# Performance work log

Hardware: AMD Instinct MI355X
Metric: run time of the kernel (lower is better)

The kernel has to match this reference:

```python
"""One inference step of a 1-layer hybrid decoder trunk: parallel head groups (stick-breaking attention + gated linear attention) with adaLN conditioning, a squared-ReLU MLP and a final RMSNorm.

Inputs:
  x_prompt (BATCH, SEQ, D_MODEL), x_sample (DEC_BATCH, DEC_SEQ, D_MODEL)
  c_prompt (BATCH, D_MODEL), c_sample (DEC_BATCH, D_MODEL)  per-sequence conditioning
  cache_k, cache_v (DEPTH, N_PHYS, PAGE_SIZE, SB_HEADS, SB_HEAD_DIM)  paged stick-breaking K/V pool
  state_gla (DEPTH, DEC_BATCH, GLA_HEADS, GLA_KEY_DIM, GLA_VAL_DIM)  GLA recurrent state
  page_table (DEC_BATCH, N_PAGES) int32, N_PAGES = PAST_LEN // PAGE_SIZE
  weights (leading DEPTH axis per layer)
Returns the tuple:
  y_prompt (BATCH, SEQ, D_MODEL)
  y_sample (DEC_BATCH, DEC_SEQ, D_MODEL)
  k_prompt, v_prompt (DEPTH, BATCH, SEQ, SB_HEADS, SB_HEAD_DIM)   new K/V rows, positions 0..SEQ-1
  state_gla_prompt (DEPTH, BATCH, GLA_HEADS, GLA_KEY_DIM, GLA_VAL_DIM)   GLA state after SEQ tokens
  k_sample, v_sample (DEPTH, DEC_BATCH, DEC_SEQ, SB_HEADS, SB_HEAD_DIM)   new K/V rows, positions PAST_LEN..
  state_gla_sample (DEPTH, DEC_BATCH, GLA_HEADS, GLA_KEY_DIM, GLA_VAL_DIM)   GLA state after the new tokens
"""
import jax, jax.numpy as jnp
from jax import lax

D_MODEL = 1024
BATCH = 2
SEQ = 8192
DEPTH = 1
DEC_BATCH = 32
DEC_SEQ = 8
PAST_LEN = 8192
PAGE_SIZE = 128

SB_HEADS = 8
SB_HEAD_DIM = 64
SB_WIDTH = SB_HEADS * SB_HEAD_DIM
SB_BLOCK = 128
SB_BIAS_INIT = -6.0
GLA_HEADS = 4
GLA_KEY_DIM = 64
GLA_VAL_DIM = 128
GLA_QK_WIDTH = GLA_HEADS * GLA_KEY_DIM
GLA_V_WIDTH = GLA_HEADS * GLA_VAL_DIM
GLA_GATE_RANK = 16
GLA_GATE_TEMP = 16.0
GLA_CHUNK = 16
MIX_WIDTH = SB_WIDTH + GLA_V_WIDTH
D_FF = 4 * D_MODEL
NORM_EPS = 1e-6
IN_SPLITS = (SB_WIDTH, SB_WIDTH, SB_WIDTH, GLA_QK_WIDTH, GLA_QK_WIDTH, GLA_V_WIDTH, GLA_V_WIDTH, GLA_GATE_RANK)
IN_WIDTH = 3 * SB_WIDTH + 2 * GLA_QK_WIDTH + 2 * GLA_V_WIDTH + GLA_GATE_RANK


def rms_norm(x, gain):
    xf = x.astype(jnp.float32)
    y = xf * lax.rsqrt(jnp.mean(xf * xf, axis=-1, keepdims=True) + NORM_EPS)
    return (y * gain.astype(jnp.float32)).astype(x.dtype)


def split_columns(p):
    parts, start = [], 0
    for w in IN_SPLITS:
        parts.append(p[..., start:start + w])
        start += w
    return parts


def sb_block(q, k, v, q_pos, k_pos, bias):
    z = (jnp.einsum("bqhd,bkhd->bhqk", q, k).astype(jnp.float32) * (SB_HEAD_DIM ** -0.5)
         + bias.astype(jnp.float32)[None, :, None, None])
    causal = (k_pos[None, :] < q_pos[:, None])[None, None]
    log_stay = jnp.where(causal, jax.nn.log_sigmoid(-z), 0.0)
    log_after = lax.cumsum(log_stay, axis=3, reverse=True) - log_stay
    w = jnp.where(causal, jnp.exp(jax.nn.log_sigmoid(z) + log_after), 0.0)
    return jnp.einsum("bhqk,bkhd->bqhd", w.astype(v.dtype), v)


def stick_breaking_attention(q, k, v, q_offset, bias):
    B, Tq, H, Dh = q.shape
    Tk = k.shape[1]
    blk = SB_BLOCK if Tq % SB_BLOCK == 0 else Tq
    n = Tq // blk
    k_pos = jnp.arange(Tk, dtype=jnp.int32)
    q_pos = (q_offset + jnp.arange(Tq, dtype=jnp.int32)).reshape(n, blk)
    qb = q.reshape(B, n, blk, H, Dh).transpose(1, 0, 2, 3, 4)
    ob = lax.map(lambda a: sb_block(a[0], k, v, a[1], k_pos, bias), (qb, q_pos))
    return ob.transpose(1, 0, 2, 3, 4).reshape(B, Tq, H, Dh)


def gla_chunked(q, k, v, log_a, s0):
    B, T, H, DK = q.shape
    DV = v.shape[-1]
    C = GLA_CHUNK if T % GLA_CHUNK == 0 else T
    n = T // C

    def blocks(t):
        return t.astype(jnp.float32).reshape(B, n, C, H, t.shape[-1]).transpose(0, 3, 1, 2, 4)

    qc = blocks(q) * (DK ** -0.5)
    kc, vc, ac = blocks(k), blocks(v), blocks(log_a)
    b = jnp.cumsum(ac, axis=3)
    b_end = b[:, :, :, -1:, :]
    q_dec = qc * jnp.exp(b)
    k_inv = kc * jnp.exp(-b)
    tri = jnp.tril(jnp.ones((C, C), dtype=bool))
    scores = jnp.where(tri, jnp.einsum("bhncd,bhnsd->bhncs", q_dec, k_inv), 0.0)
    o_intra = jnp.einsum("bhncs,bhnsv->bhncv", scores, vc)
    ds = jnp.einsum("bhncd,bhncv->nbhdv", kc * jnp.exp(b_end - b), vc)
    decay = jnp.exp(b_end[:, :, :, 0, :]).transpose(2, 0, 1, 3)

    def step(s, inp):
        dec, d = inp
        return dec[..., None] * s + d, s

    s_final, s_start = lax.scan(step, s0.astype(jnp.float32), (decay, ds))
    o_inter = jnp.einsum("bhncd,nbhdv->bhncv", q_dec, s_start)
    o = (o_intra + o_inter).transpose(0, 2, 3, 1, 4).reshape(B, T, H, DV)
    return o.astype(v.dtype), s_final


def hybrid_layer(x, c, k_past, v_past, gla_s0, q_offset, w_ada, b_ada, g_mix, w_in, b_sb,
                 w_gla_gate, b_gla_gate, g_gla_out, w_out, g_ffn, w_up, w_down):
    B, T, _ = x.shape
    mod = jax.nn.silu(c) @ w_ada + b_ada
    sh1, sc1, ga1, sh2, sc2, ga2 = [m[:, None, :] for m in jnp.split(mod, 6, axis=-1)]
    h = rms_norm(x, g_mix) * (1.0 + sc1) + sh1
    q_sb, k_sb, v_sb, q_g, k_g, v_g, r_g, a_low = split_columns(h @ w_in)
    q_sb = q_sb.reshape(B, T, SB_HEADS, SB_HEAD_DIM)
    k_sb = k_sb.reshape(B, T, SB_HEADS, SB_HEAD_DIM)
    v_sb = v_sb.reshape(B, T, SB_HEADS, SB_HEAD_DIM)
    k_all = k_sb if k_past is None else jnp.concatenate([k_past, k_sb], axis=1)
    v_all = v_sb if v_past is None else jnp.concatenate([v_past, v_sb], axis=1)
    o_sb = stick_breaking_attention(q_sb, k_all, v_all, q_offset, b_sb).reshape(B, T, SB_WIDTH)
    log_a = jax.nn.log_sigmoid((a_low @ w_gla_gate + b_gla_gate).astype(jnp.float32)) / GLA_GATE_TEMP
    o_g, s_new = gla_chunked(q_g.reshape(B, T, GLA_HEADS, GLA_KEY_DIM),
                             k_g.reshape(B, T, GLA_HEADS, GLA_KEY_DIM),
                             v_g.reshape(B, T, GLA_HEADS, GLA_VAL_DIM),
                             log_a.reshape(B, T, GLA_HEADS, GLA_KEY_DIM), gla_s0)
    o_g = rms_norm(o_g, g_gla_out).reshape(B, T, GLA_V_WIDTH) * jax.nn.silu(r_g)
    x = x + ga1 * (jnp.concatenate([o_sb, o_g], axis=-1) @ w_out)
    h2 = rms_norm(x, g_ffn) * (1.0 + sc2) + sh2
    x = x + ga2 * (jnp.square(jax.nn.relu(h2 @ w_up)) @ w_down)
    return x, k_sb, v_sb, s_new


def setup_inputs(seed: int = 0) -> dict:
    key = jax.random.key(seed)
    ks = jax.random.split(key, 24)
    n_pages = PAST_LEN // PAGE_SIZE
    n_used = DEC_BATCH * n_pages
    n_phys = n_used + max(1, n_used // 4)
    f32 = jnp.float32
    nrm = lambda k, s, sc: jax.random.normal(k, s, f32) * sc
    perm = jax.random.permutation(ks[7], n_phys)[:n_used].astype(jnp.int32)
    return {
        "x_prompt": nrm(ks[0], (BATCH, SEQ, D_MODEL), 1.0),
        "x_sample": nrm(ks[1], (DEC_BATCH, DEC_SEQ, D_MODEL), 1.0),
        "c_prompt": nrm(ks[2], (BATCH, D_MODEL), 1.0),
        "c_sample": nrm(ks[3], (DEC_BATCH, D_MODEL), 1.0),
        "cache_k": nrm(ks[4], (DEPTH, n_phys, PAGE_SIZE, SB_HEADS, SB_HEAD_DIM), 1.0),
        "cache_v": nrm(ks[5], (DEPTH, n_phys, PAGE_SIZE, SB_HEADS, SB_HEAD_DIM), 1.0),
        "state_gla": nrm(ks[6], (DEPTH, DEC_BATCH, GLA_HEADS, GLA_KEY_DIM, GLA_VAL_DIM), 0.3),
        "page_table": perm.reshape(DEC_BATCH, n_pages),
        "w_ada": nrm(ks[8], (DEPTH, D_MODEL, 6 * D_MODEL), 0.5 * D_MODEL ** -0.5),
        "b_ada": nrm(ks[9], (DEPTH, 6 * D_MODEL), 0.01),
        "g_mix": 1.0 + nrm(ks[10], (DEPTH, D_MODEL), 0.02),
        "w_in": nrm(ks[11], (DEPTH, D_MODEL, IN_WIDTH), D_MODEL ** -0.5),
        "b_sb": SB_BIAS_INIT + nrm(ks[20], (DEPTH, SB_HEADS), 0.5),
        "w_gla_gate": nrm(ks[12], (DEPTH, GLA_GATE_RANK, GLA_QK_WIDTH), GLA_GATE_RANK ** -0.5),
        "b_gla_gate": nrm(ks[13], (DEPTH, GLA_QK_WIDTH), 0.01),
        "g_gla_out": 1.0 + nrm(ks[14], (DEPTH, GLA_VAL_DIM), 0.02),
        "w_out": nrm(ks[15], (DEPTH, MIX_WIDTH, D_MODEL), MIX_WIDTH ** -0.5),
        "g_ffn": 1.0 + nrm(ks[16], (DEPTH, D_MODEL), 0.02),
        "w_up": nrm(ks[17], (DEPTH, D_MODEL, D_FF), D_MODEL ** -0.5),
        "w_down": nrm(ks[18], (DEPTH, D_FF, D_MODEL), D_FF ** -0.5),
        "g_final": 1.0 + nrm(ks[19], (D_MODEL,), 0.02),
    }


def reference(x_prompt, x_sample, c_prompt, c_sample, cache_k, cache_v, state_gla, page_table,
              w_ada, b_ada, g_mix, w_in, b_sb, w_gla_gate, b_gla_gate, g_gla_out, w_out,
              g_ffn, w_up, w_down, g_final):
    n_dec = x_sample.shape[0]
    past_len = page_table.shape[1] * cache_k.shape[2]
    xp, xs = x_prompt, x_sample
    kp_l, vp_l, sp_l, ks_l, vs_l, ss_l = [], [], [], [], [], []
    for l in range(DEPTH):
        wl = (w_ada[l], b_ada[l], g_mix[l], w_in[l], b_sb[l], w_gla_gate[l], b_gla_gate[l],
              g_gla_out[l], w_out[l], g_ffn[l], w_up[l], w_down[l])
        s0 = jnp.zeros((xp.shape[0], GLA_HEADS, GLA_KEY_DIM, GLA_VAL_DIM), jnp.float32)
        xp, kp, vp, sp = hybrid_layer(xp, c_prompt, None, None, s0, 0, *wl)
        k_past = cache_k[l][page_table].reshape(n_dec, past_len, SB_HEADS, SB_HEAD_DIM)
        v_past = cache_v[l][page_table].reshape(n_dec, past_len, SB_HEADS, SB_HEAD_DIM)
        xs, kn, vn, sn = hybrid_layer(xs, c_sample, k_past, v_past, state_gla[l], past_len, *wl)
        kp_l.append(kp); vp_l.append(vp); sp_l.append(sp)
        ks_l.append(kn); vs_l.append(vn); ss_l.append(sn)
    y_prompt = rms_norm(xp, g_final)
    y_sample = rms_norm(xs, g_final)
    return (y_prompt, y_sample, jnp.stack(kp_l), jnp.stack(vp_l), jnp.stack(sp_l),
            jnp.stack(ks_l), jnp.stack(vs_l), jnp.stack(ss_l))
```

## Files before the change

kernel.hip:

```cpp
#include <hip/hip_runtime.h>
#include <hip/hip_bf16.h>
#include <cstdio>
#include <cstdint>
namespace pg8 {
#define PG8_LAS __attribute__((address_space(3)))
typedef unsigned short bf16_t;
typedef short bf16x8 __attribute__((ext_vector_type(8)));
typedef float f32x4 __attribute__((ext_vector_type(4)));
typedef unsigned u32x4 __attribute__((ext_vector_type(4)));
constexpr int BM = 256, BK = 64, HALF = 128, HTB = HALF * BK * 2  , STAGE_BYTES = 8 * HTB, NXCD = 8, WGM = 8;

__host__ __device__ __forceinline__ int lds_byte(int r, int c) { const int st = (r >> 4) * 2 + (c >> 5), rr = r & 15, cc = c & 31, ob = rr * 64 + cc * 2; return st * 1024 + (ob ^ (((ob >> 9) & 1) << 5)); }
__host__ __device__ __forceinline__ void stage_rc(int b, int& R, int& C) { const int st = b / 1024, sb = b % 1024, swz = sb ^ (((sb >> 9) & 1) << 5); R = (st >> 1) * 16 + swz / 64; C = (st & 1) * 32 + (swz % 64) / 2; }
__host__ __device__ __forceinline__ int perm32(int rho) { const int n = rho >> 4, i = rho & 15; return 8 * (i >> 2) + 4 * n + (i & 3); }

struct Unit { int pm, pn; };
struct Gemm { const bf16_t* A; const bf16_t* Bt; int M, N, K; };

struct StaticOrder {
    int nM, nN, nwg, G, c;
    __host__ __device__ void init(int M, int N, int G_, int c_) { nM = M / BM; nN = N / BM; nwg = nM * nN; G = G_; c = c_; }
    __host__ __device__ bool next(int i, Unit& u) const {
        const long L = (long)i * G + c; if (L >= nwg) return false;
        int wgid = (int)L; { const int q = nwg / NXCD, r = nwg % NXCD, xcd = wgid % NXCD, off = wgid / NXCD; wgid = (xcd < r ? xcd * (q + 1) : r * (q + 1) + (xcd - r) * q) + off; }
// ... 411 lines not shown
}
__device__ __forceinline__ void qk(f32x16&c0,f32x16&c1,lds_cptr kp,const bf16x8*qr,const f32x16&bv){
  bf16x8 kf[8];
  #pragma unroll
  for(int d0=0;d0<4;++d0){ kf[2*d0]=*(const __attribute__((address_space(3))) bf16x8*)(kp+d0*2048); kf[2*d0+1]=*(const __attribute__((address_space(3))) bf16x8*)(kp+d0*2048+512); }
  c0=SBA_MFMA(kf[0],qr[0],bv); c1=SBA_MFMA(kf[1],qr[0],bv);
  #pragma unroll
  for(int d0=1;d0<4;++d0){ c0=SBA_MFMA(kf[2*d0],qr[d0],c0); c1=SBA_MFMA(kf[2*d0+1],qr[d0],c1); }
}
__device__ __forceinline__ void attn_unit(int b,int h,int qb,const bf16*Q,const bf16*__restrict__ K,const bf16*__restrict__ V,bf16*O,char*shm,float bias2){
  int tid_=threadIdx.x; asm volatile("":"+v"(tid_)); const int tid=tid_,lane=tid&63,r32=lane&31,hi=lane>>5; const int wid=__builtin_amdgcn_readfirstlane(tid>>6);
  const long rowbase=(long)b*SEQ; const int q0=qb*QB;
  const bf16*Qw=Q+(rowbase+q0+wid*QBLK)*DM+h*D;
  const bf16*Kh=K+rowbase*DM+h*D,*Vh=V+rowbase*DM+h*D;
  const unsigned lds0=(unsigned)(uintptr_t)shm;
  const bf16*ksrc=Kh+(long)lane*DM+wid*8;
  const bf16*vsrc=Vh+(long)(16*(wid&3)+(lane>>2))*DM+(wid>>2)*32+(lane&3)*8;
  const unsigned kdst=lds0+LDS_K+wid*1024, vdst=lds0+LDS_V+wid*1024;
  const int NT=(q0+QB)/KVBLK;
  #define DMA8_K(s_,slot_) do{ const long t_=(long)(NT-1-(s_))*KVBLK*DM; glds16(ksrc+t_,(unsigned)__builtin_amdgcn_readfirstlane(kdst+(slot_)*SLOTB)); }while(0)
  #define DMA8_V(s_,slot_) do{ const long t_=(long)(NT-1-(s_))*KVBLK*DM; glds16(vsrc+t_,(unsigned)__builtin_amdgcn_readfirstlane(vdst+(slot_)*SLOTB)); }while(0)
  bf16x8 qr[4];
  #pragma unroll
  for(int d0=0;d0<4;++d0)qr[d0]=*reinterpret_cast<const bf16x8*>(&Qw[(long)r32*DM+d0*16+hi*8]);
  DMA8_K(0,0);
  DMA8_K(1,1); DMA8_V(0,0);
  DMA8_K(2,2); DMA8_V(1,1);
  const int kperm=16*((r32>>2)&1)+(r32&3)+4*(r32>>3);
  const lds_cptr shm3=(lds_cptr)shm; const lds_cptr kp0=shm3+LDS_K+hi*1024+kperm*16; const lds_cptr vp0=shm3+LDS_V+((lane>>4)&1)*32+(lane&3)*8+(16*hi+((lane&15)>>2))*64;
  f32x16 o[2];o[0]=f32x16{};o[1]=f32x16{}; f32x16 bv;
  #pragma unroll
  for(int r=0;r<16;++r)bv[r]=bias2;
  asm volatile("":"+v"(bv));
  float carry=1.f; const int qrel=wid*QBLK+r32;
  f32x16 a0,a1,b0,b1;
  asm volatile("s_waitcnt vmcnt(4) lgkmcnt(0)\n\ts_barrier":::"memory");
  qk(a0,a1,kp0,qr,bv);
  int ks1=1,vs0=0;
  #define STEP8(C0,C1,N0,N1,st_) do{ const int st=(st_); \
    if(st+2<NT) asm volatile("s_waitcnt vmcnt(2) lgkmcnt(0)\n\ts_barrier":::"memory"); else if(st+2==NT) asm volatile("s_waitcnt vmcnt(1) lgkmcnt(0)\n\ts_barrier":::"memory"); else asm volatile("s_waitcnt vmcnt(0) lgkmcnt(0)\n\ts_barrier":::"memory"); \
    { const int kfree=(ks1==0)?2:ks1-1; const int vfree=(vs0==0)?2:vs0-1; if(st+3<NT) DMA8_K(st+3,kfree); if(st+2<NT) DMA8_V(st+2,vfree); } \
    if(st+1<NT) qk(N0,N1,kp0+ks1*SLOTB,qr,bv); \
    __builtin_amdgcn_sched_barrier(0); \
    if(st<4) weights<true>(C0,C1,carry,hi,qrel-64*(3-st)-16*hi); else weights<false>(C0,C1,carry,hi,0); \
    pv(o,vp0+vs0*SLOTB,C0,C1); \
    ks1=(ks1==2)?0:ks1+1; vs0=(vs0==2)?0:vs0+1; }while(0)
  for(int it=0;it<NT;it+=2){ STEP8(a0,a1,b0,b1,it); STEP8(b0,b1,a0,a1,it+1); }
  #undef STEP8
  #undef DMA8_K
  #undef DMA8_V
  bf16*Ow=O+(rowbase+q0+wid*QBLK)*OP+h*D;
  { bf16*stg=(bf16*)(shm+LDS_OST)+wid*2048;
    #pragma unroll
    for(int r=0;r<16;++r){const int orow=sba::crow(r,hi);
      #pragma unroll
      for(int d0=0;d0<2;++d0)stg[orow*64+d0*32+r32]=__float2bfloat16(o[d0][r]);}
    asm volatile("s_waitcnt lgkmcnt(0)":::"memory");
    #pragma unroll
    for(int i=0;i<4;++i){const int row=i*8+(lane>>3),ch=lane&7; const u32x4 v=*(const u32x4*)(stg+row*64+ch*8); *(u32x4*)(Ow+(long)row*OP+ch*8)=v;} }
  asm volatile("s_waitcnt vmcnt(0) lgkmcnt(0)\n\ts_barrier":::"memory");
}
}
namespace sbd {
using sba::bf16x8; using sba::f32x16; using sba::u32x4; using sba::bf16; using sba::crow; using sba::cvtpk_s;
typedef float f32x4 __attribute__((ext_vector_type(4)));
#define RLXA __ATOMIC_RELAXED, __HIP_MEMORY_SCOPE_AGENT
template<bool NEWK> __device__ __forceinline__ void weights32(f32x16&c,float&carry,int hi,int q){
  #pragma unroll
  for(int r=0;r<16;++r){ float e=__builtin_amdgcn_exp2f(c[r]);
    if(NEWK){ const int kv=crow(r,hi); if(kv>=8||kv>=q)e=0.f; }
    c[r]=1.f+e; }
  float P2[4],P3[4],T[4],Tl[4],Th[4],off[4];
  #pragma unroll
  for(int k=0;k<4;++k){ P2[k]=c[4*k]*c[4*k+1]; P3[k]=P2[k]*c[4*k+2]; T[k]=__builtin_amdgcn_rcpf(P3[k]*c[4*k+3]); }
  #pragma unroll
  for(int k=0;k<4;++k){ auto s=__builtin_amdgcn_permlane32_swap(__float_as_uint(T[k]),__float_as_uint(T[k]),false,false); Tl[k]=__uint_as_float(s[0]); Th[k]=__uint_as_float(s[1]); }
  float E=carry;
  #pragma unroll
  for(int k=3;k>=0;--k){ off[k]=hi?E:E*Th[k]; E=E*(Tl[k]*Th[k]); }
  carry=E;
  #pragma unroll
  for(int k=0;k<4;++k){ const float g=T[k]*off[k], R1=c[4*k]*g, R2=P2[k]*g, R3=P3[k]*g; c[4*k]=R1-g; c[4*k+1]=R2-R1; c[4*k+2]=R3-R2; c[4*k+3]=off[k]-R3; }
}
struct Raw { f32x4 k[8]; float v[32]; };
typedef unsigned u32x2v __attribute__((ext_vector_type(2)));
__device__ __forceinline__ void load_tile(Raw&R,__amdgpu_buffer_rsrc_t rk,__amdgpu_buffer_rsrc_t rv,unsigned ub,int kvo,int vvo){
  #pragma unroll
  for(int i=0;i<8;++i) R.k[i]=__builtin_bit_cast(f32x4,__builtin_amdgcn_raw_buffer_load_b128(rk,kvo,(int)(ub+(unsigned)i*8192u),2));
  #pragma unroll
  for(int ks=0;ks<2;++ks)
    #pragma unroll
    for(int j=0;j<8;++j){ const unsigned so=ub+(unsigned)(16*ks+8*(j>>2)+(j&3))*2048u;
      #pragma unroll
      for(int d0=0;d0<2;++d0) R.v[(d0*2+ks)*8+j]=__uint_as_float(__builtin_amdgcn_raw_buffer_load_b32(rv,vvo+128*d0,(int)so,2)); }
}
struct Frag { bf16x8 k[4]; bf16x8 v[4]; };
__device__ __forceinline__ void cvt_tile(Frag&F,const Raw&R,__attribute__((address_space(3))) char*kl,int kwo,int kro){
  #pragma unroll
  for(int i=0;i<8;++i){ u32x2v p; p[0]=cvtpk_s(R.k[i][0],R.k[i][1]); p[1]=cvtpk_s(R.k[i][2],R.k[i][3]); *(__attribute__((address_space(3))) u32x2v*)(kl+kwo+i*576)=p; }
  #pragma unroll
  for(int i=0;i<4;++i){ u32x4 p;
    #pragma unroll
    for(int j=0;j<4;++j) p[j]=cvtpk_s(R.v[8*i+2*j],R.v[8*i+2*j+1]);
    F.v[i]=__builtin_bit_cast(bf16x8,p); }
  #pragma unroll
  for(int d0=0;d0<4;++d0) F.k[d0]=*(const __attribute__((address_space(3))) bf16x8*)(kl+kro+32*d0);
}
template<bool NEWK> __device__ __forceinline__ void tile_step(const Frag&F,const bf16x8*qr,const float bias2,f32x16*o,float&carry,int hi,int q){
  f32x16 c;
  #pragma unroll
  for(int r=0;r<16;++r)c[r]=bias2;
  #pragma unroll
  for(int d0=0;d0<4;++d0) c=SBA_MFMA(F.k[d0],qr[d0],c);
  weights32<NEWK>(c,carry,hi,q);
  u32x4 pw[2];
  #pragma unroll
  for(int k=0;k<2;++k)
    #pragma unroll
    for(int j=0;j<4;++j) pw[k][j]=cvtpk_s(c[8*k+2*j],c[8*k+2*j+1]);
  #pragma unroll
  for(int d0=0;d0<2;++d0)
    #pragma unroll
    for(int ks=0;ks<2;++ks) o[d0]=SBA_MFMA(__builtin_bit_cast(bf16x8,pw[ks]),F.v[d0*2+ks],o[d0]);
}
__device__ __forceinline__ void decode_wave(int smp,int j,int h,const float*cache_k,const float*cache_v,const int*page_table,const bf16*Q,const bf16*Kn,const bf16*Vn,const float*b_sb,
                                            float*part,float*rtot,unsigned*cnt,bf16*MIX,__attribute__((address_space(3))) char*kl){
  int tid_=threadIdx.x; asm volatile("":"+v"(tid_)); const int lane=tid_&63,r32=lane&31,hi=lane>>5;
  const float bias2=b_sb[h]*1.4426950408889634f;
  const long srow=16384+8*smp;
  bf16x8 qr[4];
  #pragma unroll
  for(int d0=0;d0<4;++d0){ bf16x8 z={0,0,0,0,0,0,0,0}; if(r32<8) z=*reinterpret_cast<const bf16x8*>(Q+(srow+r32)*512+h*64+d0*16+hi*8); qr[d0]=z; }
  f32x16 o[2]; o[0]=f32x16{}; o[1]=f32x16{}; float carry=1.f;
  if(j==7){
    Frag F;
    #pragma unroll
    for(int d0=0;d0<4;++d0){ bf16x8 z={0,0,0,0,0,0,0,0}; if(r32<8) z=*reinterpret_cast<const bf16x8*>(Kn+(srow+r32)*512+h*64+d0*16+hi*8); F.k[d0]=z; }
    #pragma unroll
    for(int d0=0;d0<2;++d0){
      bf16x8 z={0,0,0,0,0,0,0,0};
      #pragma unroll
      for(int jj=0;jj<4;++jj) z[jj]=*reinterpret_cast<const short*>(Vn+(srow+4*hi+jj)*512+h*64+32*d0+r32);
      F.v[d0*2]=z; F.v[d0*2+1]=(bf16x8){0,0,0,0,0,0,0,0}; }
    tile_step<true>(F,qr,bias2,o,carry,hi,r32);
  }
  const int*pt=page_table+smp*64+8*j;
  Raw R; Frag F;
  const int kvo=(lane>>4)*2048+(lane&15)*16, vvo=(4*hi*512+r32)*4;
  const int kwo=(lane>>4)*144+(lane&15)*8, kro=r32*144+16*hi;
  const __amdgpu_buffer_rsrc_t rk=__builtin_amdgcn_make_buffer_rsrc((void*)cache_k,0,671088640,0x00020000), rv=__builtin_amdgcn_make_buffer_rsrc((void*)cache_v,0,671088640,0x00020000);
  #define UOFF(tt) ((unsigned)__builtin_amdgcn_readfirstlane((int)(((((unsigned)pt[(tt)>>2]*128u+(unsigned)(((tt)&3)*32))*8u+(unsigned)h)*64u)*4u)))
  #define LOADT(R_,tt) load_tile(R_,rk,rv,UOFF(tt),kvo,vvo)
  LOADT(R,31); cvt_tile(F,R,kl,kwo,kro);
  for(int tt=31;tt>=0;--tt){
    if(tt>0) LOADT(R,tt-1);
    tile_step<false>(F,qr,bias2,o,carry,hi,r32);
    if(tt>0) cvt_tile(F,R,kl,kwo,kro);
  }
  #undef UOFF
  #undef LOADT
  const int unit=smp*8+j;
  int l2_=threadIdx.x; asm volatile("":"+v"(l2_)); const int lane2=l2_&63, r32b=lane2&31, hib=lane2>>5;
  unsigned*pp=(unsigned*)part+((size_t)unit*8+h)*512;
  #pragma unroll
  for(int r=0;r<4;++r)
    #pragma unroll
    for(int d0=0;d0<2;++d0) __hip_atomic_store(pp+(r+4*hib)*64+32*d0+r32b,__float_as_uint(o[d0][r]),RLXA);
  if(lane2<8) __hip_atomic_store((unsigned*)rtot+((size_t)unit*8+h)*8+lane2,__float_as_uint(carry),RLXA);
  asm volatile("s_waitcnt vmcnt(0)":::"memory");
  unsigned old=0u;
  if(lane2==0) old=__hip_atomic_fetch_add(cnt+64*(smp*8+h),1u,RLXA);
  old=(unsigned)__builtin_amdgcn_readfirstlane((int)old);
  if(old==7u){
    const int q=lane2>>3,dc=(lane2&7)*8; float acc[8];
    #pragma unroll
    for(int i=0;i<8;++i)acc[i]=0.f;
    float f=1.f;
    for(int jj=7;jj>=0;--jj){ const size_t u=(size_t)smp*8+jj; const unsigned*src=(const unsigned*)part+(u*8+h)*512+q*64+dc;
      #pragma unroll
      for(int i=0;i<8;++i) acc[i]+=f*__uint_as_float(__hip_atomic_load(src+i,RLXA));
      f*=__uint_as_float(__hip_atomic_load((const unsigned*)rtot+(u*8+h)*8+q,RLXA)); }
    u32x4 w; w[0]=cvtpk_s(acc[0],acc[1]); w[1]=cvtpk_s(acc[2],acc[3]); w[2]=cvtpk_s(acc[4],acc[5]); w[3]=cvtpk_s(acc[6],acc[7]);
    *(u32x4*)(MIX+(srow+q)*1024+h*64+dc)=w;
  }
}
}
namespace gla {
using sba::bf16; using sba::cvtpk_s;
typedef short bf16x8 __attribute__((ext_vector_type(8)));
typedef short bf16x4 __attribute__((ext_vector_type(4)));
typedef float f32x4 __attribute__((ext_vector_type(4)));
typedef unsigned u32x4 __attribute__((ext_vector_type(4)));
typedef unsigned u32x2 __attribute__((ext_vector_type(2)));
#define GLAS __attribute__((address_space(3)))
constexpr int GP=1792;
constexpr int L_QD=0,L_KI=9216,L_KET=18432,L_VT=27648,L_DEC=46080,L_EXR=46336,L_TOT=46592,L_SSQ=48640,L_END=50688;
#define GMFMA(a,b,c) __builtin_amdgcn_mfma_f32_16x16x32_bf16((a),(b),(c),0,0,0)
__device__ __forceinline__ float bf2f(short s){ return __uint_as_float(((unsigned)(unsigned short)s)<<16); }
__device__ __forceinline__ short f2bf(float f){ return (short)(cvtpk_s(f,0.f)&0xffffu); }
template<int MODE,bool FULL> __device__ __forceinline__ void chunk(const bf16*G,bf16*MIX,long m0,int ntok,int h,GLAS char*L,f32x4(&S)[4],const float(&wg)[16],float bg,float gain,float&dseg){
  int tid_=threadIdx.x; asm volatile("":"+v"(tid_)); const int tid=tid_,lane=tid&63,c=lane,fr=lane&15,fq=lane>>4; const int w=__builtin_amdgcn_readfirstlane(tid>>6); const int g=w;
  const short*Gs=(const short*)G;
  float bl[8]; float run=0.f;
  bf16x8 al0[8],al1[8]; short kraw[8],qraw[8],vraw[16];
  #pragma unroll
  for(int i=0;i<8;++i){ const int t=8*g+i; const bool ok=FULL||t<ntok; const long row=ok?(m0+t):m0; const bf16x8*ap=(const bf16x8*)(Gs+row*GP+1536); al0[i]=ap[0]; al1[i]=ap[1];
    kraw[i]=Gs[row*GP+256+64*h+c]; qraw[i]=(MODE==1)?Gs[row*GP+64*h+c]:(short)0; }
  #pragma unroll
  for(int i=0;i<16;++i){ const int t=16*(tid>>7)+i; const bool ok=FULL||t<ntok; const long row=ok?(m0+t):m0; vraw[i]=Gs[row*GP+512+128*h+(tid&127)]; }
  #pragma unroll
  for(int i=0;i<8;++i){ const int t=8*g+i; float la=0.f;
    if(FULL||t<ntok){ const bf16x8 a0=al0[i],a1=al1[i]; float x=bg;
      #pragma unroll
      for(int j=0;j<8;++j){ x+=bf2f(a0[j])*wg[j]; x+=bf2f(a1[j])*wg[8+j]; }
      la=(fminf(x,0.f)-__logf(1.f+__expf(-fabsf(x))))*0.0625f; }
    run+=la; bl[i]=run; }
  GLAS float*TOT=(GLAS float*)(L+L_TOT);
  TOT[g*64+c]=run;
  __syncthreads();
  float prefix=0.f,total=0.f;
  #pragma unroll
  for(int gg=0;gg<8;++gg){ const float v=TOT[gg*64+c]; total+=v; if(gg<g)prefix+=v; }
  const float bref=0.5f*total;
  float ke[8];
  #pragma unroll
  for(int i=0;i<8;++i){ const int t=8*g+i; const float b=prefix+bl[i]; float kk=0.f,qq=0.f;
    if(FULL||t<ntok){ kk=bf2f(kraw[i]); if(MODE==1) qq=bf2f(qraw[i]); }
    ke[i]=kk*__expf(total-b);
    if(MODE==1){ *(GLAS short*)(L+L_QD+t*144+c*2)=f2bf(qq*0.125f*__expf(b-bref)); *(GLAS short*)(L+L_KI+t*144+c*2)=f2bf(kk*__expf(bref-b)); } }
  { u32x4 p; p[0]=cvtpk_s(ke[0],ke[1]); p[1]=cvtpk_s(ke[2],ke[3]); p[2]=cvtpk_s(ke[4],ke[5]); p[3]=cvtpk_s(ke[6],ke[7]); *(GLAS u32x4*)(L+L_KET+c*144+g*16)=p; }
  if(g==0){ const float d=__expf(total); ((GLAS float*)(L+L_DEC))[c]=d; ((GLAS float*)(L+L_EXR))[c]=__expf(bref); dseg*=d; }
  { const int dv=tid&127,tg=tid>>7; float vv[16];
    #pragma unroll
    for(int i=0;i<16;++i){ const int t=16*tg+i; vv[i]=(FULL||t<ntok)?bf2f(vraw[i]):0.f; }
    u32x4 p0,p1;
    #pragma unroll
    for(int j=0;j<4;++j){ p0[j]=cvtpk_s(vv[2*j],vv[2*j+1]); p1[j]=cvtpk_s(vv[8+2*j],vv[8+2*j+1]); }
    *(GLAS u32x4*)(L+L_VT+dv*144+tg*32)=p0; *(GLAS u32x4*)(L+L_VT+dv*144+tg*32+16)=p1; }
  __syncthreads();
  const int dvl=16*w+fr;
// ... 130 lines not shown
      for(int p=0;p<KS;++p) v+=red[((sub*KS+p)*16+r)*64+lane];
      epi(32*tm+crow(r,hi),32*tn+r32,v); } }
  __syncthreads();
}
struct EpiResGateS { const float*base; float*out; const float*gate; int ld;
  __device__ __forceinline__ void operator()(int row,int col,float v)const{ const size_t o=(size_t)row*ld+col; out[o]=base[o]+gate[(size_t)(2+(row>>3))*6144+col]*v; } };
struct EpiRelu2S { unsigned short*H; int ld;
  __device__ __forceinline__ void operator()(int row,int col,float v)const{ const float a=fmaxf(v,0.f); H[(size_t)row*ld+col]=(unsigned short)(sba::cvtpk_s(a*a,0.f)&0xffffu); } };
}
__device__ __forceinline__ float wave_sum(float v) {
#pragma unroll
    for (int o = 1; o < 64; o <<= 1) v += __shfl_xor(v, o);
    return v;
}
__device__ __forceinline__ void p0_transpose_item(const float* W, int K, int Nreal, int Npad, bf16* WT, LAS float* scr, int item, int lane) {
    const int nblk = Npad / 32, kb = item / nblk, nb = item % nblk, k0 = 64 * kb, n0 = 32 * nb;
    const int n = n0 + (lane & 31);
#pragma unroll 8
    for (int i = 0; i < 32; ++i) { const int kk = 2 * i + (lane >> 5); scr[kk * 33 + (lane & 31)] = (n < Nreal) ? W[(size_t)(k0 + kk) * Nreal + n] : 0.f; }
    LDS_WAIT(); asm volatile("" ::: "memory");
    const int c = lane & 7;
#pragma unroll
    for (int j = 0; j < 4; ++j) { const int nn = (lane >> 3) + 8 * j; const LAS float* s = scr + (8 * c) * 33 + nn;
        v4u o; o.x = pk2(s[0 * 33], s[1 * 33]); o.y = pk2(s[2 * 33], s[3 * 33]); o.z = pk2(s[4 * 33], s[5 * 33]); o.w = pk2(s[6 * 33], s[7 * 33]);
        *(GAS v4u*)(WT + (size_t)(n0 + nn) * K + k0 + 8 * c) = o; }
    LDS_WAIT(); asm volatile("" ::: "memory");
}
__device__ __forceinline__ void norm_mod_row_bf16(int lane, const float* xrow, const float* gain, const float* sc, const float* sh, bf16* orow) {
    const f32x4* xr = (const f32x4*)xrow + lane; f32x4 v[4]; float s = 0.f;
#pragma unroll
    for (int j = 0; j < 4; ++j) { v[j] = xr[64 * j]; s += (v[j].x * v[j].x + v[j].y * v[j].y) + (v[j].z * v[j].z + v[j].w * v[j].w); }
    const float rstd = rsqrtf(wave_sum(s) * (1.f / D) + NORM_EPS);
    unsigned long long* o8 = (unsigned long long*)orow + lane;
#pragma unroll
    for (int j = 0; j < 4; ++j) { const f32x4 g = ((const f32x4*)gain)[lane + 64 * j], a = ((const f32x4*)sc)[lane + 64 * j], b = ((const f32x4*)sh)[lane + 64 * j];
        const f32x4 y = v[j] * rstd * g * (a + 1.f) + b;
        o8[64 * j] = (unsigned long long)pk2(y.x, y.y) | ((unsigned long long)pk2(y.z, y.w) << 32); }
}
__device__ __forceinline__ void norm_row_f32_inplace(int lane, float* xrow, const float* gain) {
    f32x4* xr = (f32x4*)xrow + lane; f32x4 v[4]; float s = 0.f;
#pragma unroll
    for (int j = 0; j < 4; ++j) { v[j] = xr[64 * j]; s += (v[j].x * v[j].x + v[j].y * v[j].y) + (v[j].z * v[j].z + v[j].w * v[j].w); }
    const float rstd = rsqrtf(wave_sum(s) * (1.f / D) + NORM_EPS);
#pragma unroll
    for (int j = 0; j < 4; ++j) { const f32x4 g = ((const f32x4*)gain)[lane + 64 * j]; xr[64 * j] = v[j] * rstd * g; }
}
__device__ __forceinline__ int bidx_of_row(int m) { return m < MP ? (m >> 13) : 2 + ((m - MP) >> 3); }

struct Args { const float* in[21]; const int* page_table; float* out; unsigned char* ws; };
static_assert(sizeof(Args) == 24 * 8, "Args has no padding");

__global__ void __launch_bounds__(NWAVES * 64, 2) mk_fwd(Args args) {
    extern __shared__ __attribute__((aligned(16))) unsigned char lds[];
    LAS unsigned char* L = (LAS unsigned char*)lds;
    volatile LAS unsigned* MISC = (volatile LAS unsigned*)(L + MISC_OFF);
    const int tid = threadIdx.x, lane = tid & 63, wave = __builtin_amdgcn_readfirstlane(tid >> 6);
    const int G = gridDim.x; const int bx = blockIdx.x; const int vcu = (G % 8 == 0) ? (bx % 8) * (G / 8) + bx / 8 : bx;
    unsigned char* ws = args.ws;
    unsigned* ctl = (unsigned*)(ws + WS_CTL);
    const float *x_prompt = args.in[0], *x_sample = args.in[1], *c_prompt = args.in[2], *c_sample = args.in[3], *cache_k = args.in[4], *cache_v = args.in[5], *state_gla = args.in[6];
    const float *w_ada = args.in[8], *b_ada = args.in[9], *g_mix = args.in[10], *w_in = args.in[11], *b_sb = args.in[12], *w_gate = args.in[13], *b_gate = args.in[14], *g_gla_out = args.in[15];
    const float *w_out = args.in[16], *g_ffn = args.in[17], *w_up = args.in[18], *w_down = args.in[19], *g_final = args.in[20];
    float* out = args.out;
    float* MOD = (float*)(ws + WS_MOD);
    bf16 *Win_t = (bf16*)(ws + WS_WIN), *Wo_t = (bf16*)(ws + WS_WO), *Wup_t = (bf16*)(ws + WS_WUP), *Wdn_t = (bf16*)(ws + WS_WDN);
    bf16 *XN = (bf16*)(ws + WS_XN), *QB = (bf16*)(ws + WS_Q), *KB = (bf16*)(ws + WS_K), *VB = (bf16*)(ws + WS_V), *GB = (bf16*)(ws + WS_G), *MIX = (bf16*)(ws + WS_MIX), *HB = (bf16*)(ws + WS_H);
    float* X1 = (float*)(ws + WS_X1);
    float *SLOC = (float*)(ws + WS_SLOC), *DSEG = (float*)(ws + WS_DSEG), *DPART = (float*)(ws + WS_DPART), *DRTOT = (float*)(ws + WS_DRTOT);
    for (int u = tid; u < (LDS_BYTES - MISC_OFF) / 4; u += NWAVES * 64) ((LAS unsigned*)(L + MISC_OFF))[u] = 0u;
    __syncthreads();
    XcdBarrier bar = xcd_barrier_post(ctl + CW_BAR, MISC + 8);
    const int gw = vcu * NWAVES + wave, NGW = G * NWAVES;

#ifdef PROBE_P0A
    for (int rep_ = 0; rep_ < 2; ++rep_) {
#else
    {
#endif
    if (vcu < 96) {
        LAS float* s = (LAS float*)L;
        for (int i = tid; i < NMODR * D; i += NWAVES * 64) { const int r = i >> 10, k = i & 1023; const float c = r < 2 ? c_prompt[r * D + k] : c_sample[(r - 2) * D + k]; s[k * NMODR + r] = c / (1.f + __expf(-c)); }
        __syncthreads();
        const int col = 64 * vcu + lane, k0 = 128 * wave;
        float acc[NMODR];
#pragma unroll
        for (int r = 0; r < NMODR; ++r) acc[r] = 0.f;
#pragma unroll 4
        for (int kk = 0; kk < 128; ++kk) { const int k = k0 + kk; const float w = w_ada[(size_t)k * MODW + col];
#pragma unroll
            for (int r = 0; r < NMODR; ++r) acc[r] += s[k * NMODR + r] * w; }
        __syncthreads();
        LAS float* red = (LAS float*)L;
#pragma unroll
        for (int r = 0; r < NMODR; ++r) red[(wave * NMODR + r) * 64 + lane] = acc[r];
        __syncthreads();
        for (int o = tid; o < NMODR * 64; o += NWAVES * 64) { const int r = o >> 6, l = o & 63; float t = b_ada[64 * vcu + l];
#pragma unroll
            for (int w8 = 0; w8 < 8; ++w8) t += red[(w8 * NMODR + r) * 64 + l];
            MOD[r * MODW + 64 * vcu + l] = t; }
        __syncthreads();
    }
    {
        LAS float* scr = (LAS float*)(L + wave * 16384);
        constexpr int I_IN = (D / 64) * (NIN / 32), I_O = (D / 64) * (D / 32), I_UP = (D / 64) * (FF / 32), I_DN = (FF / 64) * (D / 32);
        constexpr int NITEMS = I_IN + I_O + I_UP + I_DN;
        for (int it = gw; it < NITEMS; it += NGW) {
            int r = it;
            if (r < I_IN) { p0_transpose_item(w_in, D, NIN_REAL, NIN, Win_t, scr, r, lane); continue; } r -= I_IN;
            if (r < I_O) { p0_transpose_item(w_out, D, D, D, Wo_t, scr, r, lane); continue; } r -= I_O;
            if (r < I_UP) { p0_transpose_item(w_up, D, FF, FF, Wup_t, scr, r, lane); continue; } r -= I_UP;
            p0_transpose_item(w_down, FF, D, D, Wdn_t, scr, r, lane);
        }
    }
    __syncthreads();
    }
    xcd_barrier(bar);
#ifdef PROBE_P0B
    for (int rep_ = 0; rep_ < 2; ++rep_)
#endif
    for (int m = gw; m < M; m += NGW) { const float* xr = m < MP ? x_prompt + (size_t)m * D : x_sample + (size_t)(m - MP) * D; const float* md = MOD + (size_t)bidx_of_row(m) * MODW;
        norm_mod_row_bf16(lane, xr, g_mix, md + 1024, md, XN + (size_t)m * D); }
    xcd_barrier(bar);
#ifdef PROBE_P1
    for (int rep_ = 0; rep_ < 2; ++rep_)
#endif
    {
        pg8::Gemm g{XN, Win_t, M, NIN, D}; pg8::StaticOrder S; S.init(M, NIN, G, bx);
        pg8::EpiInProj E{QB, KB, VB, GB, out + OK_P, out + OV_P, out + OK_S - (size_t)MP * 512, out + OV_S - (size_t)MP * 512, QSCALE};
        pg8::gemm_phase<pg8::EpiInProj, pg8::StaticOrder, true, true>(L, g, S, E);
    }
    xcd_barrier(bar);
#if defined(PROBE_GLA2) || defined(PROBE_GLA1)
    for (int rep_ = 0; rep_ < 2; ++rep_)
#endif
    for (int u = vcu; u < 256; u += G) gla::pass1_unit(u, (const gla::bf16*)GB, w_gate, b_gate, g_gla_out, SLOC, DSEG, (LAS char*)L);
    xcd_barrier(bar);
    for (int rep = 0; rep < 2; ++rep) {
        const bool do_sb = ((vcu & 1) == rep);
        if (do_sb) {
#ifdef PROBE_SB2
            for (int rep_ = 0; rep_ < 2; ++rep_)
#endif
            for (int v = vcu; v < 256; v += G) {
                const int bh = v >> 4, s = v & 15, b = bh >> 3, h = bh & 7; const float bias2 = b_sb[h] * 1.4426950408889634f;
                sb8::attn_unit(b, h, 31 - s, (const sba::bf16*)QB, (const sba::bf16*)KB, (const sba::bf16*)VB, (sba::bf16*)MIX, (char*)lds, bias2);
                sb8::attn_unit(b, h, s, (const sba::bf16*)QB, (const sba::bf16*)KB, (const sba::bf16*)VB, (sba::bf16*)MIX, (char*)lds, bias2);
            }
        } else {
#ifdef PROBE_DEC2
            for (int rep_ = 0; rep_ < 2; ++rep_)
#endif
            for (int u = vcu; u < 256; u += G)
                sbd::decode_wave(u >> 3, u & 7, wave, cache_k, cache_v, args.page_table, (const sba::bf16*)QB, (const sba::bf16*)KB, (const sba::bf16*)VB, b_sb, DPART, DRTOT, ctl + CW_DEC, (sba::bf16*)MIX, (LAS char*)L + wave * 5120);
            asm volatile("s_waitcnt vmcnt(0)" ::: "memory"); __syncthreads();
        }
    }
#if defined(PROBE_GLA2)
    for (int rep_ = 0; rep_ < 2; ++rep_)
#endif
    for (int u = vcu; u < 256; u += G) gla::pass3_unit(u, (const gla::bf16*)GB, (gla::bf16*)MIX, w_gate, b_gate, g_gla_out, SLOC, DSEG, out + OSG_P, (LAS char*)L);
    for (int u = vcu; u < 128; u += G) gla::sample_unit(u, (const gla::bf16*)GB, (gla::bf16*)MIX, w_gate, b_gate, g_gla_out, state_gla, out + OSG_S, (LAS char*)L);
    xcd_barrier(bar);
#ifdef PROBE_P3
    for (int rep_ = 0; rep_ < 2; ++rep_)
#endif
    {
        pg8::Gemm g{MIX, Wo_t, MP, D, D}; pg8::StaticOrder S; S.init(MP, D, G, bx);
        pg8::EpiResGate E{x_prompt, x_sample - (size_t)MP * D, X1, MOD + 2048};
        pg8::gemm_phase<pg8::EpiResGate, pg8::StaticOrder, true, true>(L, g, S, E);
        thin::EpiResGateS Es{x_sample, X1 + (size_t)MP * D, MOD + 2048, D};
        for (int t0 = vcu; t0 < 256; t0 += G) thin::run<8>(MIX + (size_t)MP * D, D, Wo_t, D, D, 32, t0, 256, (LAS float*)L, Es);
    }
    xcd_barrier(bar);
    for (int m = gw; m < M; m += NGW) { const float* md = MOD + (size_t)bidx_of_row(m) * MODW; norm_mod_row_bf16(lane, X1 + (size_t)m * D, g_ffn, md + 4096, md + 3072, XN + (size_t)m * D); }
    xcd_barrier(bar);
#ifdef PROBE_P4
    for (int rep_ = 0; rep_ < 2; ++rep_)
#endif
    {
        pg8::Gemm g{XN, Wup_t, MP, FF, D}; pg8::StaticOrder S; S.init(MP, FF, G, bx);
        pg8::EpiRelu2 E{HB, FF};
        pg8::gemm_phase<pg8::EpiRelu2, pg8::StaticOrder, true, true>(L, g, S, E);
        thin::EpiRelu2S Es{HB + (size_t)MP * FF, FF};
        for (int t0 = 4 * vcu; t0 < 1024; t0 += 4 * G) thin::run<2>(XN + (size_t)MP * D, D, Wup_t, D, D, 128, t0, 1024, (LAS float*)L, Es);
    }
    xcd_barrier(bar);
#ifdef PROBE_P5
    for (int rep_ = 0; rep_ < 2; ++rep_)
#endif
    {
        pg8::Gemm g{HB, Wdn_t, MP, D, FF}; pg8::StaticOrder S; S.init(MP, D, G, bx);
        pg8::EpiResGate E{X1, X1, out + OY, MOD + 5120};
        pg8::gemm_phase<pg8::EpiResGate, pg8::StaticOrder, true, true>(L, g, S, E);
        thin::EpiResGateS Es{X1 + (size_t)MP * D, out + OY + (size_t)MP * D, MOD + 5120, D};
        for (int t0 = vcu; t0 < 256; t0 += G) thin::run<8>(HB + (size_t)MP * FF, FF, Wdn_t, FF, FF, 32, t0, 256, (LAS float*)L, Es);
    }
    xcd_barrier(bar);
    for (int m = gw; m < M; m += NGW) norm_row_f32_inplace(lane, out + OY + (size_t)m * D, g_final);
}

extern "C" void kernel_launch(void* const* d_in, const int* in_sizes, int n_in, void* d_out, int out_size, void* d_ws, size_t ws_size, hipStream_t stream) {
    static int grid = 0;
    if (grid == 0) {
        if (n_in != 21 || (size_t)out_size != OUT_TOTAL || ws_size < WS_END) { fprintf(stderr, "kernel_launch: unexpected sizes: n_in %d out %d ws %zu\n", n_in, out_size, ws_size); grid = -1; return; }
        int dev = 0, cus = 0, per_cu = 0;
        if (hipGetDevice(&dev) != hipSuccess || hipDeviceGetAttribute(&cus, hipDeviceAttributeMultiprocessorCount, dev) != hipSuccess) { grid = -1; return; }
        if (hipFuncSetAttribute((const void*)mk_fwd, hipFuncAttributeMaxDynamicSharedMemorySize, LDS_BYTES) != hipSuccess) { fprintf(stderr, "kernel_launch: hipFuncSetAttribute failed\n"); grid = -1; return; }
        if (hipOccupancyMaxActiveBlocksPerMultiprocessor(&per_cu, (const void*)mk_fwd, NWAVES * 64, LDS_BYTES) != hipSuccess || per_cu < 1) { fprintf(stderr, "kernel_launch: occupancy query says %d\n", per_cu); }
        (void)hipGetLastError();
        grid = cus;
    }
    if (grid < 0) return;
    if (hipMemsetAsync((char*)d_ws + WS_CTL, 0, CTL_ZERO_BYTES, stream) != hipSuccess) return;
    Args a{};
    for (int i = 0; i < 21; ++i) a.in[i] = (const float*)d_in[i];
    a.page_table = (const int*)d_in[7]; a.out = (float*)d_out; a.ws = (unsigned char*)d_ws;
    hipLaunchKernelGGL(mk_fwd, dim3(grid), dim3(NWAVES * 64), LDS_BYTES, stream, a);
    const hipError_t le = hipPeekAtLastError();
    if (le != hipSuccess) fprintf(stderr, "kernel_launch: launch failed: %s\n", hipGetErrorName(le));
}
```

Before: 1.103 ms.

## Vectorize decode V loads via LDS transpose, batch adaLN weight loads, split transpose work

The paged decode attention now loads V tiles with 128-bit buffer loads, the same way as K, instead of many scalar 32-bit loads. It stages them through LDS and reads them back with transposing LDS reads to build the MFMA fragments, which enlarges the per-wave LDS slice. The adaLN modulation GEMV prefetches 16 weight values per batch through buffer loads, with scheduling barriers between uses. In the prologue, the weight-transpose work is restricted to workgroups 96 and above when the grid is large. Disabled probe macros are also added.

```diff
diff --git a/kernel.hip b/kernel.hip
--- a/kernel.hip
+++ b/kernel.hip
@@ -517,29 +517,26 @@
   #pragma unroll
   for(int k=0;k<4;++k){ const float g=T[k]*off[k], R1=c[4*k]*g, R2=P2[k]*g, R3=P3[k]*g; c[4*k]=R1-g; c[4*k+1]=R2-R1; c[4*k+2]=R3-R2; c[4*k+3]=off[k]-R3; }
 }
-struct Raw { f32x4 k[8]; float v[32]; };
+struct Raw { f32x4 k[8]; f32x4 v[8]; };
 typedef unsigned u32x2v __attribute__((ext_vector_type(2)));
-__device__ __forceinline__ void load_tile(Raw&R,__amdgpu_buffer_rsrc_t rk,__amdgpu_buffer_rsrc_t rv,unsigned ub,int kvo,int vvo){
+__device__ __forceinline__ void load_tile(Raw&R,__amdgpu_buffer_rsrc_t rk,__amdgpu_buffer_rsrc_t rv,unsigned ub,int kvo){
   #pragma unroll
   for(int i=0;i<8;++i) R.k[i]=__builtin_bit_cast(f32x4,__builtin_amdgcn_raw_buffer_load_b128(rk,kvo,(int)(ub+(unsigned)i*8192u),2));
   #pragma unroll
-  for(int ks=0;ks<2;++ks)
-    #pragma unroll
-    for(int j=0;j<8;++j){ const unsigned so=ub+(unsigned)(16*ks+8*(j>>2)+(j&3))*2048u;
-      #pragma unroll
-      for(int d0=0;d0<2;++d0) R.v[(d0*2+ks)*8+j]=__uint_as_float(__builtin_amdgcn_raw_buffer_load_b32(rv,vvo+128*d0,(int)so,2)); }
+  for(int i=0;i<8;++i) R.v[i]=__builtin_bit_cast(f32x4,__builtin_amdgcn_raw_buffer_load_b128(rv,kvo,(int)(ub+(unsigned)i*8192u),2));
 }
 struct Frag { bf16x8 k[4]; bf16x8 v[4]; };
-__device__ __forceinline__ void cvt_tile(Frag&F,const Raw&R,__attribute__((address_space(3))) char*kl,int kwo,int kro){
-  #pragma unroll
-  for(int i=0;i<8;++i){ u32x2v p; p[0]=cvtpk_s(R.k[i][0],R.k[i][1]); p[1]=cvtpk_s(R.k[i][2],R.k[i][3]); *(__attribute__((address_space(3))) u32x2v*)(kl+kwo+i*576)=p; }
-  #pragma unroll
-  for(int i=0;i<4;++i){ u32x4 p;
-    #pragma unroll
-    for(int j=0;j<4;++j) p[j]=cvtpk_s(R.v[8*i+2*j],R.v[8*i+2*j+1]);
-    F.v[i]=__builtin_bit_cast(bf16x8,p); }
+__device__ __forceinline__ void cvt_tile(Frag&F,const Raw&R,__attribute__((address_space(3))) char*kl,int kwo,int kro,int vwo,int vro){
+  #pragma unroll
+  for(int i=0;i<8;++i){ u32x2v p; p[0]=cvtpk_s(R.k[i][0],R.k[i][1]); p[1]=cvtpk_s(R.k[i][2],R.k[i][3]); *(__attribute__((address_space(3))) u32x2v*)(kl+kwo+i*576)=p;
+                        u32x2v q; q[0]=cvtpk_s(R.v[i][0],R.v[i][1]); q[1]=cvtpk_s(R.v[i][2],R.v[i][3]); *(__attribute__((address_space(3))) u32x2v*)(kl+4608+vwo+i*256)=q; }
   #pragma unroll
   for(int d0=0;d0<4;++d0) F.k[d0]=*(const __attribute__((address_space(3))) bf16x8*)(kl+kro+32*d0);
+  #pragma unroll
+  for(int d0=0;d0<2;++d0)
+    #pragma unroll
+    for(int ks=0;ks<2;++ks){ const sba::s16x4 lo=sba::vtr((sba::lds_cptr)(kl+4608+vro+d0*2048+ks*1024)), hh=sba::vtr((sba::lds_cptr)(kl+4608+vro+d0*2048+ks*1024+512));
+      F.v[d0*2+ks]=(bf16x8){lo[0],lo[1],lo[2],lo[3],hh[0],hh[1],hh[2],hh[3]}; }
 }
 template<bool NEWK> __device__ __forceinline__ void tile_step(const Frag&F,const bf16x8*qr,const float bias2,f32x16*o,float&carry,int hi,int q){
   f32x16 c;
@@ -581,16 +578,17 @@
   }
   const int*pt=page_table+smp*64+8*j;
   Raw R; Frag F;
-  const int kvo=(lane>>4)*2048+(lane&15)*16, vvo=(4*hi*512+r32)*4;
+  const int kvo=(lane>>4)*2048+(lane&15)*16;
   const int kwo=(lane>>4)*144+(lane&15)*8, kro=r32*144+16*hi;
+  const int vwo=((lane&15)>>3)*2048+(lane>>4)*64+(lane&7)*8, vro=((lane>>4)&1)*32+(lane&3)*8+(4*hi+((lane&15)>>2))*64;
   const __amdgpu_buffer_rsrc_t rk=__builtin_amdgcn_make_buffer_rsrc((void*)cache_k,0,671088640,0x00020000), rv=__builtin_amdgcn_make_buffer_rsrc((void*)cache_v,0,671088640,0x00020000);
   #define UOFF(tt) ((unsigned)__builtin_amdgcn_readfirstlane((int)(((((unsigned)pt[(tt)>>2]*128u+(unsigned)(((tt)&3)*32))*8u+(unsigned)h)*64u)*4u)))
-  #define LOADT(R_,tt) load_tile(R_,rk,rv,UOFF(tt),kvo,vvo)
-  LOADT(R,31); cvt_tile(F,R,kl,kwo,kro);
+  #define LOADT(R_,tt) load_tile(R_,rk,rv,UOFF(tt),kvo)
+  LOADT(R,31); cvt_tile(F,R,kl,kwo,kro,vwo,vro);
   for(int tt=31;tt>=0;--tt){
     if(tt>0) LOADT(R,tt-1);
     tile_step<false>(F,qr,bias2,o,carry,hi,r32);
-    if(tt>0) cvt_tile(F,R,kl,kwo,kro);
+    if(tt>0) cvt_tile(F,R,kl,kwo,kro,vwo,vro);
   }
   #undef UOFF
   #undef LOADT
@@ -887,13 +885,21 @@
         for (int i = tid; i < NMODR * D; i += NWAVES * 64) { const int r = i >> 10, k = i & 1023; const float c = r < 2 ? c_prompt[r * D + k] : c_sample[(r - 2) * D + k]; s[k * NMODR + r] = c / (1.f + __expf(-c)); }
         __syncthreads();
         const int col = 64 * vcu + lane, k0 = 128 * wave;
+        const __amdgpu_buffer_rsrc_t rw = __builtin_amdgcn_make_buffer_rsrc((void*)w_ada, 0, D * MODW * 4, 0x00020000);
         float acc[NMODR];
 #pragma unroll
         for (int r = 0; r < NMODR; ++r) acc[r] = 0.f;
-#pragma unroll 4
-        for (int kk = 0; kk < 128; ++kk) { const int k = k0 + kk; const float w = w_ada[(size_t)k * MODW + col];
-#pragma unroll
-            for (int r = 0; r < NMODR; ++r) acc[r] += s[k * NMODR + r] * w; }
+#pragma unroll 1
+        for (int kb = 0; kb < 128; kb += 16) {
+            float wv[16];
+#pragma unroll
+            for (int i = 0; i < 16; ++i) wv[i] = __uint_as_float(__builtin_amdgcn_raw_buffer_load_b32(rw, col * 4, (k0 + kb + i) * MODW * 4, 2));
+#pragma unroll
+            for (int i = 0; i < 16; ++i) { const int k = k0 + kb + i;
+#pragma unroll
+                for (int r = 0; r < NMODR; ++r) acc[r] += s[k * NMODR + r] * wv[i];
+                if ((i & 1) == 1) { asm volatile("" ::: "memory"); __builtin_amdgcn_sched_barrier(0); } }
+        }
         __syncthreads();
         LAS float* red = (LAS float*)L;
 #pragma unroll
@@ -909,7 +915,9 @@
         LAS float* scr = (LAS float*)(L + wave * 16384);
         constexpr int I_IN = (D / 64) * (NIN / 32), I_O = (D / 64) * (D / 32), I_UP = (D / 64) * (FF / 32), I_DN = (FF / 64) * (D / 32);
         constexpr int NITEMS = I_IN + I_O + I_UP + I_DN;
-        for (int it = gw; it < NITEMS; it += NGW) {
+        const bool split = G > 96; const int tw = split ? (vcu - 96) * NWAVES + wave : gw, TNW = split ? (G - 96) * NWAVES : NGW;
+        if (!split || vcu >= 96)
+        for (int it = tw; it < NITEMS; it += TNW) {
             int r = it;
             if (r < I_IN) { p0_transpose_item(w_in, D, NIN_REAL, NIN, Win_t, scr, r, lane); continue; } r -= I_IN;
             if (r < I_O) { p0_transpose_item(w_out, D, D, D, Wo_t, scr, r, lane); continue; } r -= I_O;
@@ -956,7 +964,7 @@
             for (int rep_ = 0; rep_ < 2; ++rep_)
 #endif
             for (int u = vcu; u < 256; u += G)
-                sbd::decode_wave(u >> 3, u & 7, wave, cache_k, cache_v, args.page_table, (const sba::bf16*)QB, (const sba::bf16*)KB, (const sba::bf16*)VB, b_sb, DPART, DRTOT, ctl + CW_DEC, (sba::bf16*)MIX, (LAS char*)L + wave * 5120);
+                sbd::decode_wave(u >> 3, u & 7, wave, cache_k, cache_v, args.page_table, (const sba::bf16*)QB, (const sba::bf16*)KB, (const sba::bf16*)VB, b_sb, DPART, DRTOT, ctl + CW_DEC, (sba::bf16*)MIX, (LAS char*)L + wave * 9216);
             asm volatile("s_waitcnt vmcnt(0)" ::: "memory"); __syncthreads();
         }
     }
@@ -977,6 +985,12 @@
         for (int t0 = vcu; t0 < 256; t0 += G) thin::run<8>(MIX + (size_t)MP * D, D, Wo_t, D, D, 32, t0, 256, (LAS float*)L, Es);
     }
     xcd_barrier(bar);
+#ifdef PROBE_BAR10
+    for (int rep_ = 0; rep_ < 10; ++rep_) xcd_barrier(bar);
+#endif
+#ifdef PROBE_P3B
+    for (int rep_ = 0; rep_ < 2; ++rep_)
+#endif
     for (int m = gw; m < M; m += NGW) { const float* md = MOD + (size_t)bidx_of_row(m) * MODW; norm_mod_row_bf16(lane, X1 + (size_t)m * D, g_ffn, md + 4096, md + 3072, XN + (size_t)m * D); }
     xcd_barrier(bar);
 #ifdef PROBE_P4
```

Measured after the change: 1.072 ms. 2.8% less time.
